# Optimization experiments

Measured on AMD Instinct MI355X. Metric: run time of the kernel, lower is better.

The kernel has to match this reference:

```python
import jax
import jax.numpy as jnp
from jax import lax
import numpy as np

D_MODEL = 2048
BATCH = 8
SEQ = 2048
DEPTH = 2

N_A_LAYERS = DEPTH // 2
N_B_LAYERS = DEPTH - N_A_LAYERS

DEEPNORM_ALPHA = (2 * DEPTH) ** 0.25
DEEPNORM_BETA = (8 * DEPTH) ** -0.25
LN_EPS = 1e-5
MACARON_WEIGHT = 0.5

D_FF = ((8 * D_MODEL // 3 + 255) // 256) * 256

RET_HEADS = 8
RET_QK_DIM = D_MODEL // RET_HEADS
RET_V_DIM = 2 * D_MODEL // RET_HEADS
RET_CHUNK = 128
RET_ROPE_BASE = 10000.0

NSA_HEADS = 16
NSA_KV_GROUPS = 4
NSA_HEAD_DIM = D_MODEL // NSA_HEADS
NSA_HEADS_PER_GROUP = NSA_HEADS // NSA_KV_GROUPS
CMP_BLOCK = 32
CMP_STRIDE = 16
CMP_HIDDEN = 4 * NSA_HEAD_DIM
SLC_BLOCK = 64
SLC_TOP = 8
WINDOW = 512
NSA_QUERY_BLOCK = 64
FORCE_BONUS = 1e4

ROPE_THETA = 500000.0
ROPE_DIMS = NSA_HEAD_DIM // 4

NEG_INF = -1e30


def layer_norm(x, g, b):
    xf = x.astype(jnp.float32)
    mu = jnp.mean(xf, axis=-1, keepdims=True)
    var = jnp.mean(jnp.square(xf - mu), axis=-1, keepdims=True)
    return ((xf - mu) * lax.rsqrt(var + LN_EPS) * g.astype(jnp.float32) + b.astype(jnp.float32)).astype(x.dtype)


def swiglu(x, w_in, w_out):
    a, u = jnp.split(x @ w_in, 2, axis=-1)
    return (jax.nn.silu(a) * u) @ w_out


def rotary(x, pos, rot_dims, theta):
    half = rot_dims // 2
    inv_freq = jnp.power(jnp.float32(theta), -jnp.arange(half, dtype=jnp.float32) / half)
    ang = pos.astype(jnp.float32)[:, None] * inv_freq[None, :]
    cos, sin = jnp.cos(ang), jnp.sin(ang)
    xf = x.astype(jnp.float32)
    x1, x2 = xf[..., :half], xf[..., half:rot_dims]
    out = jnp.concatenate([x1 * cos - x2 * sin, x2 * cos + x1 * sin, xf[..., rot_dims:]], axis=-1)
    return out.astype(x.dtype)


def retention(x, w_in, gn_g, gn_b, w_out):
    bsz, t_len, _ = x.shape
    h, dk, dv = RET_HEADS, RET_QK_DIM, RET_V_DIM
    proj = x @ w_in
    q, k, v, g = jnp.split(proj, [h * dk, 2 * h * dk, 2 * h * dk + h * dv], axis=-1)
    heads = lambda t, d: t.reshape(bsz, t_len, h, d).transpose(0, 2, 1, 3)
    pos = jnp.arange(t_len)
    q = rotary(heads(q, dk), pos, dk, RET_ROPE_BASE).astype(jnp.float32)
    k = rotary(heads(k, dk), pos, dk, RET_ROPE_BASE).astype(jnp.float32) * (dk ** -0.5)
    v = heads(v, dv).astype(jnp.float32)

    log_gamma = jnp.log(1.0 - jnp.power(2.0, -5.0 - jnp.arange(h, dtype=jnp.float32)))
    c = RET_CHUNK
    n_chunks = t_len // c
    idx = jnp.arange(c, dtype=jnp.float32)
    diff = idx[:, None] - idx[None, :]
    decay_inner = jnp.where(diff >= 0, jnp.exp(log_gamma[:, None, None] * jnp.maximum(diff, 0.0)), 0.0)
    xi = jnp.exp(log_gamma[:, None] * (idx + 1.0))[..., None]
    zeta = jnp.exp(log_gamma[:, None] * (c - 1.0 - idx))[..., None]
    gamma_c = jnp.exp(log_gamma * c)[:, None, None]

    chunk = lambda t: t.reshape(bsz, h, n_chunks, c, t.shape[-1]).transpose(2, 0, 1, 3, 4)

    def step(state, inp):
        qi, ki, vi = inp
        s = jnp.einsum('bhnd,bhmd->bhnm', qi, ki) * decay_inner
        inner = jnp.einsum('bhnm,bhmv->bhnv', s, vi)
        cross = jnp.einsum('bhnd,bhdv->bhnv', qi, state) * xi
        new_state = jnp.einsum('bhmd,bhmv->bhdv', ki * zeta, vi) + gamma_c * state
        return new_state, inner + cross

    state0 = jnp.zeros((bsz, h, dk, dv), jnp.float32)
    _, out = lax.scan(step, state0, (chunk(q), chunk(k), chunk(v)))
    out = out.transpose(1, 0, 3, 2, 4).reshape(bsz, t_len, h, dv)
    mu = jnp.mean(out, axis=-1, keepdims=True)
    var = jnp.mean(jnp.square(out - mu), axis=-1, keepdims=True)
    gn = (out - mu) * lax.rsqrt(var + LN_EPS)
    gn = gn.reshape(bsz, t_len, h * dv) * gn_g.astype(jnp.float32) + gn_b.astype(jnp.float32)
    y = jax.nn.silu(g.astype(jnp.float32)) * gn
    return y.astype(x.dtype) @ w_out


def nsa_shared_kv(h, kv_w, cmp_pos, cmp_w1, cmp_b1, cmp_w2):
    bsz, t_len, _ = h.shape
    g, hd = NSA_KV_GROUPS, NSA_HEAD_DIM
    kv = (h @ kv_w).reshape(bsz, t_len, 6, g, hd).transpose(2, 0, 3, 1, 4)
    n_cmp = (t_len - CMP_BLOCK) // CMP_STRIDE + 1
    blk = jnp.arange(n_cmp)[:, None] * CMP_STRIDE + jnp.arange(CMP_BLOCK)[None, :]
    blocks = kv[0:2][:, :, :, blk, :] + cmp_pos[:, None, None, None]
    flat = blocks.reshape(2, bsz, g, n_cmp, CMP_BLOCK * hd)
    hid = jax.nn.gelu(jnp.einsum('cbgnf,cfe->cbgne', flat, cmp_w1) + cmp_b1[:, None, None, None])
    comp = jnp.einsum('cbgne,ced->cbgnd', hid, cmp_w2)
    pos = jnp.arange(t_len)
    cmp_end = jnp.arange(n_cmp) * CMP_STRIDE + CMP_BLOCK - 1
    k_cmp = rotary(comp[0], cmp_end, ROPE_DIMS, ROPE_THETA)
    v_cmp = comp[1]
    k_slc = rotary(kv[2], pos, ROPE_DIMS, ROPE_THETA)
    k_win = rotary(kv[4], pos, ROPE_DIMS, ROPE_THETA)
    return (k_cmp, v_cmp, k_slc, kv[3], k_win, kv[5])


def overlap_matrix(t_len):
    n_cmp = (t_len - CMP_BLOCK) // CMP_STRIDE + 1
    n_slc = t_len // SLC_BLOCK
    cs = np.arange(n_cmp)[:, None] * CMP_STRIDE
    ss = np.arange(n_slc)[None, :] * SLC_BLOCK
    return jnp.asarray(((cs < ss + SLC_BLOCK) & (cs + CMP_BLOCK > ss)).astype(np.float32))


def nsa_attention(x, kvs, w_in, w_out):
    k_cmp, v_cmp, k_slc, v_slc, k_win, v_win = kvs
    bsz, t_len, _ = x.shape
    h, g, hg, hd = NSA_HEADS, NSA_KV_GROUPS, NSA_HEADS_PER_GROUP, NSA_HEAD_DIM
    proj = x @ w_in
    q = proj[..., :h * hd].reshape(bsz, t_len, g, hg, hd).transpose(0, 2, 3, 1, 4)
    gates = jax.nn.sigmoid(proj[..., h * hd:].astype(jnp.float32)).reshape(bsz, t_len, g, hg, 3).transpose(0, 2, 3, 1, 4)
    pos = jnp.arange(t_len)
    q = rotary(q, pos, ROPE_DIMS, ROPE_THETA) * (hd ** -0.5)

    n_cmp = k_cmp.shape[2]
    cmp_end = jnp.arange(n_cmp) * CMP_STRIDE + CMP_BLOCK - 1
    cmp_mask = cmp_end[None, :] <= pos[:, None]
    has_cmp = jnp.any(cmp_mask, axis=-1).astype(jnp.float32)[:, None]
    s_cmp = jnp.einsum('bgitd,bgnd->bgitn', q, k_cmp).astype(jnp.float32)
    p_cmp = jax.nn.softmax(jnp.where(cmp_mask, s_cmp, NEG_INF), axis=-1) * has_cmp
    o_cmp = jnp.einsum('bgitn,bgnd->bgitd', p_cmp.astype(v_cmp.dtype), v_cmp)

    n_slc = t_len // SLC_BLOCK
    top = min(SLC_TOP, n_slc)
    p_slc = jnp.einsum('bgitn,nj->bgtj', p_cmp, overlap_matrix(t_len))
    blk_ids = jnp.arange(n_slc)
    cur = pos // SLC_BLOCK
    valid = (blk_ids * SLC_BLOCK)[None, :] <= pos[:, None]
    forced = (blk_ids[None, :] == 0) | (blk_ids[None, :] == cur[:, None]) | (blk_ids[None, :] == cur[:, None] - 1)
    score = jnp.where(valid, p_slc + jnp.where(forced, FORCE_BONUS, 0.0), -1.0)
    _, sel_idx = lax.top_k(score, top)

    k_slc_blk = k_slc.reshape(bsz, g, n_slc, SLC_BLOCK, hd)
    v_slc_blk = v_slc.reshape(bsz, g, n_slc, SLC_BLOCK, hd)
    pad = ((0, 0), (0, 0), (WINDOW, 0), (0, 0))
    k_win_pad = jnp.pad(k_win, pad)
    v_win_pad = jnp.pad(v_win, pad)
    qb_len = NSA_QUERY_BLOCK
    n_qb = t_len // qb_len
    gather = jax.vmap(jax.vmap(lambda kb, ib: kb[ib]))

    def block_fn(qb):
        s0 = qb * qb_len
        q_b = lax.dynamic_slice_in_dim(q, s0, qb_len, axis=3)
        t_b = s0 + jnp.arange(qb_len)
        idx_b = lax.dynamic_slice_in_dim(sel_idx, s0, qb_len, axis=2)
        kg = gather(k_slc_blk, idx_b).reshape(bsz, g, qb_len, top * SLC_BLOCK, hd)
        vg = gather(v_slc_blk, idx_b).reshape(bsz, g, qb_len, top * SLC_BLOCK, hd)
        tok = (idx_b[..., None] * SLC_BLOCK + jnp.arange(SLC_BLOCK)).reshape(bsz, g, qb_len, top * SLC_BLOCK)
        m_slc = tok <= t_b[:, None]
        s = jnp.einsum('bgiqd,bgqkd->bgiqk', q_b, kg).astype(jnp.float32)
        p = jax.nn.softmax(jnp.where(m_slc[:, :, None], s, NEG_INF), axis=-1)
        o_s = jnp.einsum('bgiqk,bgqkd->bgiqd', p.astype(vg.dtype), vg)
        kw = lax.dynamic_slice_in_dim(k_win_pad, s0, WINDOW + qb_len, axis=2)
        vw = lax.dynamic_slice_in_dim(v_win_pad, s0, WINDOW + qb_len, axis=2)
        kpos = s0 - WINDOW + jnp.arange(WINDOW + qb_len)
        m_win = (kpos[None, :] >= 0) & (kpos[None, :] <= t_b[:, None]) & (kpos[None, :] > t_b[:, None] - WINDOW)
        sw = jnp.einsum('bgiqd,bgkd->bgiqk', q_b, kw).astype(jnp.float32)
        pw = jax.nn.softmax(jnp.where(m_win, sw, NEG_INF), axis=-1)
        o_w = jnp.einsum('bgiqk,bgkd->bgiqd', pw.astype(vw.dtype), vw)
        return o_s, o_w

    o_slc, o_win = lax.map(block_fn, jnp.arange(n_qb))
    o_slc = jnp.moveaxis(o_slc, 0, 3).reshape(bsz, g, hg, t_len, hd)
    o_win = jnp.moveaxis(o_win, 0, 3).reshape(bsz, g, hg, t_len, hd)

    o = gates[..., 0:1] * o_cmp + gates[..., 1:2] * o_slc + gates[..., 2:3] * o_win
    o = o.astype(x.dtype).transpose(0, 3, 1, 2, 4).reshape(bsz, t_len, h * hd)
    return o @ w_out


def setup_inputs(seed: int = 0) -> dict:
    key = jax.random.key(seed)
    ks = jax.random.split(key, 24)
    f32 = jnp.float32

    def w(k, shape, fan_in, scale=1.0):
        return jax.random.normal(k, shape, f32) * (scale * fan_in ** -0.5)

    ret_cols = 2 * RET_HEADS * RET_QK_DIM + 2 * RET_HEADS * RET_V_DIM
    nsa_cols = NSA_HEADS * NSA_HEAD_DIM + 3 * NSA_HEADS
    return {
        "x": jax.random.normal(ks[0], (BATCH, SEQ, D_MODEL), f32),
        "ln_g": 1.0 + 0.02 * jax.random.normal(ks[1], (DEPTH, 3, D_MODEL), f32),
        "ln_b": 0.02 * jax.random.normal(ks[2], (DEPTH, 3, D_MODEL), f32),
        "ffn1_w_in": w(ks[3], (DEPTH, D_MODEL, 2 * D_FF), D_MODEL),
        "ffn1_w_out": w(ks[4], (DEPTH, D_FF, D_MODEL), D_FF, DEEPNORM_BETA),
        "ffn2_w_in": w(ks[5], (DEPTH, D_MODEL, 2 * D_FF), D_MODEL),
        "ffn2_w_out": w(ks[6], (DEPTH, D_FF, D_MODEL), D_FF, DEEPNORM_BETA),
        "ret_w_in": w(ks[7], (N_A_LAYERS, D_MODEL, ret_cols), D_MODEL),
        "ret_gn_g": 1.0 + 0.02 * jax.random.normal(ks[8], (N_A_LAYERS, RET_HEADS * RET_V_DIM), f32),
# ... rest of the reference not shown
```

## Files before the change

kernel.hip:

```cpp
#include <hip/hip_runtime.h>
#include <hip/hip_cooperative_groups.h>
#include <cstdint>
#include <cstdio>
namespace cg = cooperative_groups;

#define LAS __attribute__((address_space(3)))
typedef unsigned short bf16_t;
typedef short bf16x8 __attribute__((ext_vector_type(8)));
typedef short s16x4 __attribute__((ext_vector_type(4)));
typedef float f32x4 __attribute__((ext_vector_type(4)));
typedef float f32x16 __attribute__((ext_vector_type(16)));
typedef unsigned u32x4 __attribute__((ext_vector_type(4)));
typedef unsigned u32x2 __attribute__((ext_vector_type(2)));
typedef LAS unsigned char* ldsp;

constexpr int BATCH = 8, T = 2048, D = 2048, M = BATCH * T, FF = 5632;
constexpr int RETC = 12288;
constexpr int KVC = 3072, NQC = 2304;
constexpr float ALPHA = 1.41421356237f, LN_EPS = 1e-5f;
constexpr float QSCALE = 0.08838834764831845f * 1.4426950408889634f;
constexpr int RC = 64;

constexpr size_t MiB = 1u << 20;
constexpr size_t W_FFN1_IN = 0;
constexpr size_t W_FFN1_OUT = W_FFN1_IN + (size_t)2 * FF * D * 2;
constexpr size_t W_FFN2_IN = W_FFN1_OUT + (size_t)D * FF * 2;
constexpr size_t W_FFN2_OUT = W_FFN2_IN + (size_t)2 * FF * D * 2;
constexpr size_t W_X0 = W_FFN2_OUT + (size_t)D * FF * 2;
constexpr size_t W_RET_IN = W_X0;
constexpr size_t W_RET_OUT = W_RET_IN + (size_t)RETC * D * 2;
constexpr size_t W_KV = W_RET_OUT + (size_t)D * 4096 * 2;
constexpr size_t W_CMP1 = W_KV + (size_t)KVC * D * 2;
constexpr size_t W_END0 = W_CMP1 + (size_t)1024 * 4096 * 2;
constexpr size_t W_NSA_Q = W_X0;
constexpr size_t W_NSA_OUT = W_NSA_Q + (size_t)NQC * D * 2;
constexpr size_t WS_XB = 216 * MiB;
constexpr size_t WS_KV = 280 * MiB;
constexpr size_t WS_R = 376 * MiB;
constexpr size_t WS_KC = 760 * MiB, WS_VC = 761 * MiB;
constexpr size_t WS_ROPE_R = 762 * MiB;
constexpr size_t WS_ROPE_N = 764 * MiB;
static_assert(W_END0 <= WS_XB, "weights region");
constexpr size_t R_H = 0;
constexpr size_t R_ACMP = 0;
constexpr size_t R_HC = 64 * MiB;
constexpr size_t R_QN = 0;
constexpr size_t R_O = 72 * MiB;

constexpr int LDS_BYTES = 135168;

__device__ __forceinline__ int opaque_tid() { int t = threadIdx.x; asm volatile("" : "+v"(t)); return t; }
__device__ __forceinline__ int rfl(int v) { return __builtin_amdgcn_readfirstlane(v); }
__device__ __forceinline__ unsigned f2bf(float f) { unsigned u = __builtin_bit_cast(unsigned, f); return (u + 0x7fffu + ((u >> 16) & 1u)) >> 16; }
__device__ __forceinline__ unsigned pk2(float lo, float hi) { unsigned r; asm volatile("v_cvt_pk_bf16_f32 %0, %1, %2" : "=v"(r) : "v"(lo), "v"(hi)); return r; }
__device__ __forceinline__ float bf2f(unsigned short b) { return __builtin_bit_cast(float, (unsigned)b << 16); }
__device__ __forceinline__ float bflo(unsigned w) { return __builtin_bit_cast(float, w << 16); }
__device__ __forceinline__ float bfhi(unsigned w) { return __builtin_bit_cast(float, w & 0xffff0000u); }
__device__ __forceinline__ float ex2(float x) { return __builtin_amdgcn_exp2f(x); }
__device__ __forceinline__ float siluf(float a) { return a * __builtin_amdgcn_rcpf(1.f + ex2(-1.4426950408889634f * a)); }
__device__ __forceinline__ float sigmf(float a) { return __builtin_amdgcn_rcpf(1.f + ex2(-1.4426950408889634f * a)); }
__device__ __forceinline__ float gelu_tanh(float x) {
    const float u = 0.7978845608028654f * (x + 0.044715f * x * x * x);
    const float e = ex2(2.8853900817779268f * u);
    const float th = 1.f - 2.f * __builtin_amdgcn_rcpf(e + 1.f);
    return 0.5f * x * (1.f + th);
}
__device__ __forceinline__ float wave_sum(float v) {
#pragma unroll
    for (int o = 1; o < 64; o <<= 1) v += __shfl_xor(v, o);
    return v;
}
__device__ __forceinline__ f32x4 mfma16(bf16x8 a, bf16x8 b, f32x4 c) { return __builtin_amdgcn_mfma_f32_16x16x32_bf16(a, b, c, 0, 0, 0); }
__device__ __forceinline__ f32x16 mfma32(bf16x8 a, bf16x8 b, f32x16 c) { return __builtin_amdgcn_mfma_f32_32x32x16_bf16(a, b, c, 0, 0, 0); }
typedef short v4i16_t __attribute__((ext_vector_type(4)));
__device__ __forceinline__ s16x4 trrd(ldsp p) { return __builtin_bit_cast(s16x4, __builtin_amdgcn_ds_read_tr16_b64_v4i16((LAS v4i16_t*)p)); }
__device__ __forceinline__ bf16x8 cat8(s16x4 lo, s16x4 hi) { return (bf16x8){lo[0], lo[1], lo[2], lo[3], hi[0], hi[1], hi[2], hi[3]}; }
__device__ __forceinline__ int vcu_of() { const int G = gridDim.x, bx = blockIdx.x; return (G % 8 == 0) ? (bx % 8) * (G / 8) + bx / 8 : bx; }

namespace pg8 {
constexpr int BM = 256, BK = 64, HALF = 128, HTB = HALF * BK * 2, STAGE_BYTES = 8 * HTB, NXCD = 8, WGM = 8;
__host__ __device__ __forceinline__ int lds_byte(int r, int c) { const int st = (r >> 4) * 2 + (c >> 5), rr = r & 15, cc = c & 31, ob = rr * 64 + cc * 2; return st * 1024 + (ob ^ (((ob >> 9) & 1) << 5)); }
__host__ __device__ __forceinline__ void stage_rc(int b, int& R, int& C) { const int st = b / 1024, sb = b % 1024, swz = sb ^ (((sb >> 9) & 1) << 5); R = (st >> 1) * 16 + swz / 64; C = (st & 1) * 32 + (swz % 64) / 2; }
__host__ __device__ __forceinline__ int perm32(int rho) { const int n = rho >> 4, i = rho & 15; return 8 * (i >> 2) + 4 * n + (i & 3); }
struct Unit { int pm, pn; };
struct Gemm { const bf16_t* A; const bf16_t* Bt; int M, N, K, lda; };
struct StaticOrder {
    int nM, nN, nwg, G, c;
    __device__ void init(int M_, int N_, int G_, int c_) { nM = M_ / BM; nN = N_ / BM; nwg = nM * nN; G = G_; c = c_; }
    __device__ bool next(int i, Unit& u) const {
        const long L = (long)i * G + c; if (L >= nwg) return false;
        int wgid = (int)L; { const int q = nwg / NXCD, r = nwg % NXCD, xcd = wgid % NXCD, off = wgid / NXCD; wgid = (xcd < r ? xcd * (q + 1) : r * (q + 1) + (xcd - r) * q) + off; }
        const int nig = WGM * nN, gid = wgid / nig, fm = gid * WGM, gsz = (nM - fm) < WGM ? (nM - fm) : WGM;
        u.pm = fm + ((wgid % nig) % gsz); u.pn = (wgid % nig) / gsz; return true;
    }
};
struct CmpOrder {
    int G, c;
    __device__ bool next(int i, Unit& u) const { const int L = i * G + c; if (L >= 64) return false; const int cc = L >> 5, r = L & 31; u.pm = cc * 16 + (r >> 1); u.pn = cc * 2 + (r & 1); return true; }
};

enum { EPI_SWIGLU = 0, EPI_RESID = 1, EPI_RET = 2, EPI_KV = 3, EPI_NSAQ = 4, EPI_CMP1 = 5 };
template <int MODE> struct Epi {
    static constexpr bool PERM = (MODE == EPI_SWIGLU || MODE == EPI_RET || MODE == EPI_CMP1);
    void* out; const float* src; int ldc; float alpha, beta; const float* tcos; const float* tsin;
    __device__ __forceinline__ void operator()(const f32x4 (&acc)[2][2][4][2], const Unit& u, int wr, int wc, int fr, int fq) const {
        if constexpr (MODE == EPI_SWIGLU) {
            bf16_t* O = (bf16_t*)out; const int col0 = u.pn * 128 + wc * 32 + 8 * fq;
#pragma unroll
            for (int ai = 0; ai < 2; ++ai)
#pragma unroll
                for (int m = 0; m < 4; ++m) {
                    const int row = u.pm * BM + ai * HALF + wr * 64 + m * 16 + fr;
                    const f32x4 a0 = acc[ai][0][m][0], a1 = acc[ai][0][m][1], u0 = acc[ai][1][m][0], u1 = acc[ai][1][m][1];
                    u32x4 w; w.x = pk2(siluf(a0[0]) * u0[0], siluf(a0[1]) * u0[1]); w.y = pk2(siluf(a0[2]) * u0[2], siluf(a0[3]) * u0[3]);
                    w.z = pk2(siluf(a1[0]) * u1[0], siluf(a1[1]) * u1[1]); w.w = pk2(siluf(a1[2]) * u1[2], siluf(a1[3]) * u1[3]);
                    *(u32x4*)(O + (size_t)row * ldc + col0) = w;
                }
        } else if constexpr (MODE == EPI_RESID) {
            float* Y = (float*)out; const int col0 = u.pn * BM + wc * 32 + 4 * fq;
#pragma unroll
            for (int ai = 0; ai < 2; ++ai)
#pragma unroll
                for (int m = 0; m < 4; ++m) {
                    const int row = u.pm * BM + ai * HALF + wr * 64 + m * 16 + fr; const size_t off = (size_t)row * ldc + col0;
#pragma unroll
                    for (int bj = 0; bj < 2; ++bj)
#pragma unroll
                        for (int n = 0; n < 2; ++n) { const f32x4 x = *(const f32x4*)(src + off + bj * HALF + n * 16); *(f32x4*)(Y + off + bj * HALF + n * 16) = x * alpha + acc[ai][bj][m][n] * beta; }
                    asm volatile("" ::: "memory");
                }
        } else if constexpr (MODE == EPI_RET) {
            bf16_t* O = (bf16_t*)out; const int colw = wc * 32 + 8 * fq;
            if (u.pn < 16) {
                const bool isk = u.pn >= 8; const int hh = u.pn & 7; const float l2g = __builtin_log2f(1.f - ex2(-5.f - (float)hh));
#pragma unroll
                for (int ai = 0; ai < 2; ++ai)
#pragma unroll
                    for (int m = 0; m < 4; ++m) {
// ... 23 lines not shown
            bool rope; float sc = 1.f;
            if constexpr (MODE == EPI_KV) { const int cidx = u.pn >> 1; rope = (cidx == 2 || cidx == 4) && wc == 0; }
            else { rope = (u.pn < 8) && wc == 0; sc = (u.pn < 8) ? alpha : 1.f; }
#pragma unroll
            for (int ai = 0; ai < 2; ++ai)
#pragma unroll
                for (int m = 0; m < 4; ++m) {
                    const int row = u.pm * BM + ai * HALF + wr * 64 + m * 16 + fr, pos = row & (T - 1);
                    f32x4 cs = (f32x4){1.f, 1.f, 1.f, 1.f}, sn = (f32x4){0.f, 0.f, 0.f, 0.f};
                    if (rope) { cs = *(const f32x4*)(tcos + pos * 16 + 4 * fq); sn = *(const f32x4*)(tsin + pos * 16 + 4 * fq); }
                    bf16_t* rp = O + (size_t)row * ldc + u.pn * BM + wc * 32 + 4 * fq;
#pragma unroll
                    for (int bj = 0; bj < 2; ++bj) { const f32x4 x1 = acc[ai][bj][m][0], x2 = acc[ai][bj][m][1];
                        const f32x4 o1 = (x1 * cs - x2 * sn) * sc, o2 = (x2 * cs + x1 * sn) * sc;
                        u32x2 w; w.x = pk2(o1[0], o1[1]); w.y = pk2(o1[2], o1[3]); *(u32x2*)(rp + bj * HALF) = w;
                        w.x = pk2(o2[0], o2[1]); w.y = pk2(o2[2], o2[3]); *(u32x2*)(rp + bj * HALF + 16) = w; }
                    asm volatile("" ::: "memory");
                }
        } else {
            bf16_t* O = (bf16_t*)out; const int colw = wc * 32 + 8 * fq;
#pragma unroll
            for (int ai = 0; ai < 2; ++ai)
#pragma unroll
                for (int m = 0; m < 4; ++m) {
                    const int row = u.pm * BM + ai * HALF + wr * 64 + m * 16 + fr; bf16_t* rp = O + (size_t)row * ldc + (u.pn & 1) * BM + colw;
#pragma unroll
                    for (int bj = 0; bj < 2; ++bj) { const float* bp = src + u.pn * BM + bj * HALF + colw; const f32x4 b0 = *(const f32x4*)bp, b1 = *(const f32x4*)(bp + 4);
                        const f32x4 v0 = acc[ai][bj][m][0] + b0, v1 = acc[ai][bj][m][1] + b1; u32x4 w;
                        w.x = pk2(gelu_tanh(v0[0]), gelu_tanh(v0[1])); w.y = pk2(gelu_tanh(v0[2]), gelu_tanh(v0[3])); w.z = pk2(gelu_tanh(v1[0]), gelu_tanh(v1[1])); w.w = pk2(gelu_tanh(v1[2]), gelu_tanh(v1[3]));
                        *(u32x4*)(rp + bj * HALF) = w; }
                    asm volatile("" ::: "memory");
                }
        }
    }
};

template <class Epi, class Sched>
__device__ __forceinline__ void gemm_phase(ldsp lds, const Gemm g, const Sched& S, const Epi& E) {
    const int tid = opaque_tid(), wid = __builtin_amdgcn_readfirstlane(tid >> 6), lane = tid & 63, wr = wid >> 2, wc = wid & 3, fr = lane & 15, fq = lane >> 4;
    const int K = g.K, nt = K / BK, lda = g.lda;
    unsigned voffA[2], voffB[2];
#pragma unroll
    for (int i = 0; i < 2; ++i) { int R, C; stage_rc(tid * 16 + i * 8192, R, C); const int Rb = Epi::PERM ? ((R & ~31) + perm32(R & 31)) : R;
        voffA[i] = (unsigned)(R * lda + C) * 2u; voffB[i] = (unsigned)(Rb * K + C) * 2u; }
    const size_t kstep = (size_t)(BK * 2);
    const size_t hstepA = (size_t)HALF * lda * 2, hstepB = (size_t)HALF * K * 2;
    const size_t tstepA = 2 * hstepA, tstepB = 2 * hstepB;
    const unsigned ldsw = (unsigned)wid * 1024u;
    const int aoff = lds_byte(wr * 64 + fr, fq * 8), boff = lds_byte(wc * 32 + fr, fq * 8);
#define PG8_SA(b, h) (((b) * 2 + (h)) * HTB)
#define PG8_SB(b, h) ((4 + (b) * 2 + (h)) * HTB)
#define PG8_STAGE(bufoff, gbase, voff) do { _Pragma("unroll") for (int _i = 0; _i < 2; ++_i) \
        __builtin_amdgcn_global_load_lds((const unsigned*)((const char*)(gbase) + (voff)[_i]), (LAS unsigned*)(lds + (bufoff) + ldsw + _i * 8192), 16, 0, 0); } while (0)
#define PG8_LDA(dst, b, h) do { _Pragma("unroll") for (int m = 0; m < 4; ++m) _Pragma("unroll") for (int k = 0; k < 2; ++k) dst[m][k] = *(const LAS bf16x8*)(lds + PG8_SA(b, h) + aoff + m * 2048 + k * 1024); } while (0)
#define PG8_LDB(dst, b, h) do { _Pragma("unroll") for (int n = 0; n < 2; ++n) _Pragma("unroll") for (int k = 0; k < 2; ++k) dst[n][k] = *(const LAS bf16x8*)(lds + PG8_SB(b, h) + boff + n * 2048 + k * 1024); } while (0)
#define PG8_MMA(ai, bj, At, Bt) do { __builtin_amdgcn_s_setprio(1); _Pragma("unroll") for (int m = 0; m < 4; ++m) _Pragma("unroll") for (int n = 0; n < 2; ++n) _Pragma("unroll") for (int k = 0; k < 2; ++k) \
        acc[ai][bj][m][n] = __builtin_amdgcn_mfma_f32_16x16x32_bf16(Bt[n][k], At[m][k], acc[ai][bj][m][n], 0, 0, 0); __builtin_amdgcn_s_setprio(0); } while (0)
#define PG8_WAIT_V(n) asm volatile("s_waitcnt vmcnt(" #n ")" ::: "memory")
#define PG8_WAIT_L(n) asm volatile("s_waitcnt lgkmcnt(" #n ")" ::: "memory")
#define PG8_BAR __builtin_amdgcn_s_barrier()
#define PG8_SCHED __builtin_amdgcn_sched_barrier(0)
    Unit cur, nxt; int ui = 0;
    if (!S.next(0, cur)) return;
    f32x4 acc[2][2][4][2];
#pragma unroll
    for (int a = 0; a < 2; ++a)
// ... 236 lines not shown
        for (int e0 = 0; e0 < 512; e0 += 8) {
            const u32x4 hv = *(const u32x4*)(hr + e0);
            const float hh[8] = {bflo(hv.x), bfhi(hv.x), bflo(hv.y), bfhi(hv.y), bflo(hv.z), bfhi(hv.z), bflo(hv.w), bfhi(hv.w)};
#pragma unroll
            for (int e = 0; e < 8; ++e)
#pragma unroll
                for (int i = 0; i < 8; ++i) acc[i] += hh[e] * w2[(size_t)(e0 + e) * 128 + 16 * i];
        }
        const int n = Rr & 127;
        if (c == 0) { const int pos = (16 * n + 31) & (T - 1); const float cs = ncos[pos * 16 + dq], sn = nsin[pos * 16 + dq]; const float x1 = acc[0], x2 = acc[1]; acc[0] = x1 * cs - x2 * sn; acc[1] = x2 * cs + x1 * sn; }
        bf16_t* o = (c == 0 ? Kc : Vc) + (size_t)Rr * 128 + dq;
#pragma unroll
        for (int i = 0; i < 8; ++i) o[16 * i] = (bf16_t)f2bf(acc[i]);
    }
}

constexpr int KSTR = 272;
__device__ __forceinline__ void load_tile64(ldsp dst, const bf16_t* src, int ld, int tid) {
#pragma unroll
    for (int i = 0; i < 2; ++i) { const int p = tid + 512 * i, r = p >> 4, ch = p & 15; const u32x4 v = *(const u32x4*)(src + (size_t)r * ld + ch * 8); *(LAS u32x4*)(dst + r * KSTR + ch * 16) = v; }
}
struct TileRegs { u32x4 k0, k1, v0, v1; };
__device__ __forceinline__ void tile_gload(TileRegs& r, const bf16_t* kp, const bf16_t* vp, int ld, int tid) {
    const int p0 = tid, p1 = tid + 512;
    r.k0 = *(const u32x4*)(kp + (size_t)(p0 >> 4) * ld + (p0 & 15) * 8); r.k1 = *(const u32x4*)(kp + (size_t)(p1 >> 4) * ld + (p1 & 15) * 8);
    r.v0 = *(const u32x4*)(vp + (size_t)(p0 >> 4) * ld + (p0 & 15) * 8); r.v1 = *(const u32x4*)(vp + (size_t)(p1 >> 4) * ld + (p1 & 15) * 8);
}
__device__ __forceinline__ void tile_lstore(ldsp Kt, ldsp Vt, const TileRegs& r, int tid) {
    const int p0 = tid, p1 = tid + 512;
    *(LAS u32x4*)(Kt + (p0 >> 4) * KSTR + (p0 & 15) * 16) = r.k0; *(LAS u32x4*)(Kt + (p1 >> 4) * KSTR + (p1 & 15) * 16) = r.k1;
    *(LAS u32x4*)(Vt + (p0 >> 4) * KSTR + (p0 & 15) * 16) = r.v0; *(LAS u32x4*)(Vt + (p1 >> 4) * KSTR + (p1 & 15) * 16) = r.v1;
}
__device__ __forceinline__ void attn_step(ldsp Kt, ldsp Vt, const bf16x8 (&qf)[8], float& mrow, float& lrow, f32x16 (&Oc)[4], int kp0, int t, int lo, bool en, int ql, int h5, int lane) {
    f32x16 s[2];
#pragma unroll
    for (int kb = 0; kb < 2; ++kb) { s[kb] = (f32x16){};
#pragma unroll
        for (int ks = 0; ks < 8; ++ks) { const bf16x8 a = *(const LAS bf16x8*)(Kt + (32 * kb + ql) * KSTR + (16 * ks + 8 * h5) * 2); s[kb] = mfma32(a, qf[ks], s[kb]); }
        __builtin_amdgcn_sched_barrier(0); }
    float mx = -1e30f;
    const int hiL = t - kp0 - 4 * h5, loL = lo - kp0 - 4 * h5;
#pragma unroll
    for (int kb = 0; kb < 2; ++kb)
#pragma unroll
        for (int r = 0; r < 16; ++r) { const int cr = 32 * kb + (r & 3) + 8 * (r >> 2); const bool v = en && cr <= hiL && cr > loL; s[kb][r] = v ? s[kb][r] : -1e30f; mx = fmaxf(mx, s[kb][r]); }
    mx = fmaxf(mx, __shfl_xor(mx, 32));
    const float mnew = fmaxf(mrow, mx), al = ex2(mrow - mnew); mrow = mnew;
    float ps = 0.f;
#pragma unroll
    for (int kb = 0; kb < 2; ++kb)
#pragma unroll
        for (int r = 0; r < 16; ++r) { const float p = s[kb][r] > -1e29f ? ex2(s[kb][r] - mnew) : 0.f; s[kb][r] = p; ps += p; }
    lrow = lrow * al + ps;
#pragma unroll
    for (int d = 0; d < 4; ++d) Oc[d] = Oc[d] * al;
    const int li = lane & 15, tq = li >> 2, tp = li & 3, gi = (lane >> 4) & 1;
#pragma unroll
    for (int kb = 0; kb < 2; ++kb)
#pragma unroll
        for (int sx = 0; sx < 2; ++sx) {
            u32x4 pw; pw.x = pk2(s[kb][8 * sx + 0], s[kb][8 * sx + 1]); pw.y = pk2(s[kb][8 * sx + 2], s[kb][8 * sx + 3]); pw.z = pk2(s[kb][8 * sx + 4], s[kb][8 * sx + 5]); pw.w = pk2(s[kb][8 * sx + 6], s[kb][8 * sx + 7]);
            const bf16x8 pf = __builtin_bit_cast(bf16x8, pw);
            const int kbase = 32 * kb + 16 * sx + 4 * h5;
#pragma unroll
            for (int d = 0; d < 4; ++d) { const int cb = 32 * d + 16 * gi + 4 * tp;
                const s16x4 lo4 = trrd(Vt + (kbase + tq) * KSTR + cb * 2), hi4 = trrd(Vt + (kbase + 8 + tq) * KSTR + cb * 2);
// ... 134 lines not shown
#pragma unroll
            for (int d = 0; d < 4; ++d)
#pragma unroll
                for (int rr = 0; rr < 4; ++rr) { u32x2 wv;
                    wv.x = pk2(bflo(Oa[d][2 * rr]) + Oc[d][4 * rr] * sc, bfhi(Oa[d][2 * rr]) + Oc[d][4 * rr + 1] * sc);
                    wv.y = pk2(bflo(Oa[d][2 * rr + 1]) + Oc[d][4 * rr + 2] * sc, bfhi(Oa[d][2 * rr + 1]) + Oc[d][4 * rr + 3] * sc);
                    *(u32x2*)(op + 32 * d + 8 * rr) = wv; }
        }
    }
    __syncthreads();
}

#ifndef COSF
#define COSF cosf
#define SINF sinf
#endif
#ifndef GMASK
#define GMASK 0xffff
#endif
constexpr int NPHASE = 26;
typedef const __attribute__((address_space(4))) Params* cparams_t;
__device__ __forceinline__ cparams_t kparams() { const __attribute__((address_space(4))) void* q = (const __attribute__((address_space(4))) void*)__builtin_amdgcn_kernarg_segment_ptr(); asm volatile("" : "+s"(q)); return (cparams_t)q; }
#define PHASE_BEGIN if (lo <= ph && ph < hi) { cparams_t pp = kparams(); unsigned char* ws = pp->ws; bf16_t* Xb = (bf16_t*)(ws + WS_XB); bf16_t* KVb = (bf16_t*)(ws + WS_KV); bf16_t* R = (bf16_t*)(ws + WS_R); bf16_t* Hb = (bf16_t*)(ws + WS_R + R_H); \
    float* rcos = (float*)(ws + WS_ROPE_R); float* rsin = rcos + 2048 * 128; float* ncos = (float*)(ws + WS_ROPE_N); float* nsin = ncos + 2048 * 16; (void)Xb; (void)KVb; (void)R; (void)Hb; (void)rcos; (void)rsin; (void)ncos; (void)nsin;
#define PHASE_END } if (lo <= ph && ph + 1 < hi) grid.sync(); ++ph;

template <int layer> __device__ __forceinline__ void run_layer(ldsp lds, cg::grid_group& grid, const int lo, const int hi, int& ph, const int G) {
        PHASE_BEGIN
            pg8::Gemm g{Xb, (const bf16_t*)(ws + W_FFN1_IN), M, 2 * FF, D, D}; pg8::StaticOrder S; S.init(M, 2 * FF, G, (int)blockIdx.x);
            pg8::Epi<pg8::EPI_SWIGLU> E{Hb, nullptr, FF, 0.f, 0.f, nullptr, nullptr};
            if (GMASK & (1 << 0)) pg8::gemm_phase(lds, g, S, E);
        PHASE_END
        PHASE_BEGIN
            pg8::Gemm g{Hb, (const bf16_t*)(ws + W_FFN1_OUT), M, D, FF, FF}; pg8::StaticOrder S; S.init(M, D, G, (int)blockIdx.x);
            pg8::Epi<pg8::EPI_RESID> E{pp->out, layer == 0 ? pp->x : pp->out, D, ALPHA, 0.5f, nullptr, nullptr};
            if (GMASK & (1 << 1)) pg8::gemm_phase(lds, g, S, E);
        PHASE_END
        PHASE_BEGIN
            ln_phase(pp->out, pp->out, Xb, pp->ln_g + layer * 3 * D, pp->ln_b + layer * 3 * D);
        PHASE_END
        if constexpr (layer == 0) {
            PHASE_BEGIN
                pg8::Gemm g{Xb, (const bf16_t*)(ws + W_RET_IN), M, RETC, D, D}; pg8::StaticOrder S; S.init(M, RETC, G, (int)blockIdx.x);
                pg8::Epi<pg8::EPI_RET> E{R, nullptr, RETC, 0.f, 0.f, rcos, rsin};
                if (GMASK & (1 << 2)) pg8::gemm_phase(lds, g, S, E);
            PHASE_END
            PHASE_BEGIN
#ifndef SKIP_RET
                ret_phase(lds, R);
#endif
            PHASE_END
            PHASE_BEGIN
                gn_phase(R, pp->gn_g, pp->gn_b);
            PHASE_END
            PHASE_BEGIN
                pg8::Gemm g{R + 8192, (const bf16_t*)(ws + W_RET_OUT), M, D, 4096, RETC}; pg8::StaticOrder S; S.init(M, D, G, (int)blockIdx.x);
                pg8::Epi<pg8::EPI_RESID> E{pp->out, pp->out, D, ALPHA, 1.0f, nullptr, nullptr};
                if (GMASK & (1 << 3)) pg8::gemm_phase(lds, g, S, E);
            PHASE_END
        } else {
            PHASE_BEGIN
                pg8::Gemm g{Xb, (const bf16_t*)(ws + W_NSA_Q), M, NQC, D, D}; pg8::StaticOrder S; S.init(M, NQC, G, (int)blockIdx.x);
                pg8::Epi<pg8::EPI_NSAQ> E{(bf16_t*)(ws + WS_R + R_QN), nullptr, NQC, QSCALE, 0.f, ncos, nsin};
                if (GMASK & (1 << 4)) pg8::gemm_phase(lds, g, S, E);
            PHASE_END
            PHASE_BEGIN
#ifndef SKIP_NSA
                nsa_phase(lds, (const bf16_t*)(ws + WS_R + R_QN), KVb, (const bf16_t*)(ws + WS_KC), (const bf16_t*)(ws + WS_VC), (bf16_t*)(ws + WS_R + R_O));
#endif
            PHASE_END
            PHASE_BEGIN
            PHASE_END
            PHASE_BEGIN
                pg8::Gemm g{(const bf16_t*)(ws + WS_R + R_O), (const bf16_t*)(ws + W_NSA_OUT), M, D, D, D}; pg8::StaticOrder S; S.init(M, D, G, (int)blockIdx.x);
                pg8::Epi<pg8::EPI_RESID> E{pp->out, pp->out, D, ALPHA, 1.0f, nullptr, nullptr};
                if (GMASK & (1 << 5)) pg8::gemm_phase(lds, g, S, E);
            PHASE_END
        }
        PHASE_BEGIN
            ln_phase(pp->out, pp->out, Xb, pp->ln_g + layer * 3 * D + D, pp->ln_b + layer * 3 * D + D);
        PHASE_END
        PHASE_BEGIN
            pg8::Gemm g{Xb, (const bf16_t*)(ws + W_FFN2_IN), M, 2 * FF, D, D}; pg8::StaticOrder S; S.init(M, 2 * FF, G, (int)blockIdx.x);
            pg8::Epi<pg8::EPI_SWIGLU> E{Hb, nullptr, FF, 0.f, 0.f, nullptr, nullptr};
            if (GMASK & (1 << 6)) pg8::gemm_phase(lds, g, S, E);
        PHASE_END
        PHASE_BEGIN
            pg8::Gemm g{Hb, (const bf16_t*)(ws + W_FFN2_OUT), M, D, FF, FF}; pg8::StaticOrder S; S.init(M, D, G, (int)blockIdx.x);
            pg8::Epi<pg8::EPI_RESID> E{pp->out, pp->out, D, ALPHA, 0.5f, nullptr, nullptr};
            if (GMASK & (1 << 7)) pg8::gemm_phase(lds, g, S, E);
        PHASE_END
        PHASE_BEGIN
            ln_phase(pp->out, pp->out, Xb, pp->ln_g + layer * 3 * D + 2 * D, pp->ln_b + layer * 3 * D + 2 * D);
        PHASE_END
        if constexpr (layer == 0) {
            PHASE_BEGIN
                pg8::Gemm g{Xb, (const bf16_t*)(ws + W_KV), M, KVC, D, D}; pg8::StaticOrder S; S.init(M, KVC, G, (int)blockIdx.x);
                pg8::Epi<pg8::EPI_KV> E{KVb, nullptr, KVC, 1.f, 0.f, ncos, nsin};
                if (GMASK & (1 << 8)) pg8::gemm_phase(lds, g, S, E);
            PHASE_END
            PHASE_BEGIN
                cmp_gather_phase(KVb, pp->cmp_pos, (bf16_t*)(ws + WS_R + R_ACMP));
            PHASE_END
            PHASE_BEGIN
                if (blockIdx.x < 64) {
                pg8::Gemm g{(const bf16_t*)(ws + WS_R + R_ACMP), (const bf16_t*)(ws + W_CMP1), 8192, 1024, 4096, 4096}; pg8::CmpOrder S{G, (int)blockIdx.x};
                pg8::Epi<pg8::EPI_CMP1> E{(bf16_t*)(ws + WS_R + R_HC), pp->cmp_b1, 512, 0.f, 0.f, nullptr, nullptr};
                pg8::gemm_phase(lds, g, S, E);
                } else {
                const int gw = ((int)blockIdx.x - 64) * 8 + rfl((int)threadIdx.x >> 6), NGW = (G - 64) * 8;
                convert_part(lds, pp->ffn1_in + (size_t)D * 2 * FF, D, 2 * FF, 2 * FF, 1, (bf16_t*)(ws + W_FFN1_IN), gw, NGW);
                convert_part(lds, pp->ffn1_out + (size_t)FF * D, FF, D, D, 0, (bf16_t*)(ws + W_FFN1_OUT), gw, NGW);
                convert_part(lds, pp->ffn2_in + (size_t)D * 2 * FF, D, 2 * FF, 2 * FF, 1, (bf16_t*)(ws + W_FFN2_IN), gw, NGW);
                convert_part(lds, pp->ffn2_out + (size_t)FF * D, FF, D, D, 0, (bf16_t*)(ws + W_FFN2_OUT), gw, NGW);
                convert_part(lds, pp->nsa_q, D, 2096, NQC, 0, (bf16_t*)(ws + W_NSA_Q), gw, NGW);
                convert_part(lds, pp->nsa_out, D, D, D, 0, (bf16_t*)(ws + W_NSA_OUT), gw, NGW);
                }
            PHASE_END
            PHASE_BEGIN
                cmp2_phase((const bf16_t*)(ws + WS_R + R_HC), pp->cmp_w2, ncos, nsin, (bf16_t*)(ws + WS_KC), (bf16_t*)(ws + WS_VC));
            PHASE_END
        }
    }

__global__ void __launch_bounds__(512, 2) yoco_fwd(Params p) {
    extern __shared__ __attribute__((aligned(16))) unsigned char lds_raw[];
    ldsp lds = (ldsp)lds_raw;
    cg::grid_group grid = cg::this_grid();
    const int G = gridDim.x;
    const int lo = p.ph_lo, hi = p.ph_hi;
    int ph = 0;
    PHASE_BEGIN
        convert_one(lds, pp->ffn1_in, D, 2 * FF, 2 * FF, 1, (bf16_t*)(ws + W_FFN1_IN));
        convert_one(lds, pp->ffn1_out, FF, D, D, 0, (bf16_t*)(ws + W_FFN1_OUT));
        convert_one(lds, pp->ffn2_in, D, 2 * FF, 2 * FF, 1, (bf16_t*)(ws + W_FFN2_IN));
        convert_one(lds, pp->ffn2_out, FF, D, D, 0, (bf16_t*)(ws + W_FFN2_OUT));
        convert_one(lds, pp->ret_in, D, RETC, RETC, 0, (bf16_t*)(ws + W_RET_IN));
        convert_one(lds, pp->ret_out, 4096, D, D, 0, (bf16_t*)(ws + W_RET_OUT));
        convert_one(lds, pp->kv_w, D, KVC, KVC, 0, (bf16_t*)(ws + W_KV));
        convert_one(lds, pp->cmp_w1, 4096, 512, 512, 0, (bf16_t*)(ws + W_CMP1));
        convert_one(lds, pp->cmp_w1 + (size_t)4096 * 512, 4096, 512, 512, 0, (bf16_t*)(ws + W_CMP1) + (size_t)512 * 4096);
        const size_t gt = (size_t)blockIdx.x * 512 + threadIdx.x, NT = (size_t)G * 512;
        for (size_t i = gt; i < (size_t)2048 * 128; i += NT) { const int pos = (int)(i >> 7), f = (int)(i & 127); const float inv = powf(10000.f, -(float)f / 128.f); const float ang = (float)pos * inv; rcos[i] = COSF(ang); rsin[i] = SINF(ang); }
        for (size_t i = gt; i < (size_t)2048 * 16; i += NT) { const int pos = (int)(i >> 4), f = (int)(i & 15); const float inv = powf(500000.f, -(float)f / 16.f); const float ang = (float)pos * inv; ncos[i] = COSF(ang); nsin[i] = SINF(ang); }
        for (size_t i = gt; i < (size_t)M * D / 8; i += NT) { const f32x4 a = *(const f32x4*)(pp->x + i * 8), b2 = *(const f32x4*)(pp->x + i * 8 + 4); u32x4 w; w.x = pk2(a[0], a[1]); w.y = pk2(a[2], a[3]); w.z = pk2(b2[0], b2[1]); w.w = pk2(b2[2], b2[3]); *(u32x4*)(Xb + i * 8) = w; }
    PHASE_END

    run_layer<0>(lds, grid, lo, hi, ph, G);
    run_layer<1>(lds, grid, lo, hi, ph, G);
#undef PHASE_BEGIN
#undef PHASE_END
}

#ifndef N_LAUNCH_MODE
#define N_LAUNCH_MODE 1
#endif
extern "C" void kernel_launch(void* const* d_in, const int* in_sizes, int n_in, void* d_out, int out_size, void* d_ws, size_t ws_size, hipStream_t stream) {
    static int inited = 0;
    if (!inited) { (void)hipFuncSetAttribute((const void*)yoco_fwd, hipFuncAttributeMaxDynamicSharedMemorySize, LDS_BYTES); inited = 1; }
    Params p{};
    p.x = (const float*)d_in[0]; p.ln_g = (const float*)d_in[1]; p.ln_b = (const float*)d_in[2];
    p.ffn1_in = (const float*)d_in[3]; p.ffn1_out = (const float*)d_in[4]; p.ffn2_in = (const float*)d_in[5]; p.ffn2_out = (const float*)d_in[6];
    p.ret_in = (const float*)d_in[7]; p.gn_g = (const float*)d_in[8]; p.gn_b = (const float*)d_in[9]; p.ret_out = (const float*)d_in[10];
    p.kv_w = (const float*)d_in[11]; p.cmp_pos = (const float*)d_in[12]; p.cmp_w1 = (const float*)d_in[13]; p.cmp_b1 = (const float*)d_in[14]; p.cmp_w2 = (const float*)d_in[15];
    p.nsa_q = (const float*)d_in[16]; p.nsa_out = (const float*)d_in[17];
    p.out = (float*)d_out; p.ws = (unsigned char*)d_ws;
#if N_LAUNCH_MODE == 1
    p.ph_lo = 0; p.ph_hi = 64;
    void* args[] = {&p};
    hipError_t e = hipLaunchCooperativeKernel((const void*)yoco_fwd, dim3(256), dim3(512), args, LDS_BYTES, stream);
    if (e != hipSuccess) fprintf(stderr, "cooperative launch failed: %s\n", hipGetErrorString(e));
#else
    for (int ph = 0; ph < 32; ++ph) { p.ph_lo = ph; p.ph_hi = ph + 1; hipLaunchKernelGGL(yoco_fwd, dim3(256), dim3(512), LDS_BYTES, stream, p); }
#endif
}
// ... 1 lines not shown
```

Baseline: 7.304 ms.

## Fuse DeepNorm LayerNorm into residual GEMM epilogues via cross-workgroup row statistics

Replaces each residual-projection GEMM followed by a separate LayerNorm phase with a single GEMM whose epilogue computes per-tile row mean/variance, publishes partial statistics to a global buffer, waits on a per-row-block atomic counter until all 8 column tiles arrive, then normalizes and writes both fp32 and bf16 outputs. This removes a grid-wide barrier and a full re-read/write pass of the activation per sub-layer. It relies on a fixed static tile assignment (LnOrder, assumes grid of 256) with spin-waiting, which risks stalls or a fallback timeout if the grid differs. It also adds an early exit in the attention step when no lane is enabled.

Result: faster. 6.954 ms (-4.8%).

```diff
diff --git a/kernel.hip b/kernel.hip
--- a/kernel.hip
+++ b/kernel.hip
@@ -40,6 +40,8 @@
 constexpr size_t WS_KC = 760 * MiB, WS_VC = 761 * MiB;
 constexpr size_t WS_ROPE_R = 762 * MiB;
 constexpr size_t WS_ROPE_N = 764 * MiB;
+constexpr size_t WS_CNT = 765 * MiB;
+constexpr size_t WS_XBUF = 766 * MiB;
 static_assert(W_END0 <= WS_XB, "weights region");
 constexpr size_t R_H = 0;
 constexpr size_t R_ACMP = 0;
@@ -47,7 +49,7 @@
 constexpr size_t R_QN = 0;
 constexpr size_t R_O = 72 * MiB;
 
-constexpr int LDS_BYTES = 135168;
+constexpr int LDS_BYTES = 143360;
 
 __device__ __forceinline__ int opaque_tid() { int t = threadIdx.x; asm volatile("" : "+v"(t)); return t; }
 __device__ __forceinline__ int rfl(int v) { return __builtin_amdgcn_readfirstlane(v); }
@@ -103,7 +105,7 @@
 template <int MODE> struct Epi {
     static constexpr bool PERM = (MODE == EPI_SWIGLU || MODE == EPI_RET || MODE == EPI_CMP1);
     void* out; const float* src; int ldc; float alpha, beta; const float* tcos; const float* tsin;
-    __device__ __forceinline__ void operator()(const f32x4 (&acc)[2][2][4][2], const Unit& u, int wr, int wc, int fr, int fq) const {
+    __device__ __forceinline__ void operator()(f32x4 (&acc)[2][2][4][2], const Unit& u, int wr, int wc, int fr, int fq) const {
         if constexpr (MODE == EPI_SWIGLU) {
             bf16_t* O = (bf16_t*)out; const int col0 = u.pn * 128 + wc * 32 + 8 * fq;
 #pragma unroll
@@ -193,6 +195,96 @@
                     asm volatile("" ::: "memory");
                 }
         }
+    }
+};
+
+struct LnOrder {
+    int vcu;
+    __device__ bool next(int i, Unit& u) const { if (i >= 2) return false; u.pm = 32 * i + (vcu >> 3); u.pn = vcu & 7; return true; }
+};
+struct EpiLN {
+    static constexpr bool PERM = false;
+    float* dst; const float* src; bf16_t* xb; const float* g; const float* b; float alpha, beta;
+    unsigned long long* xbuf; unsigned* cnt; ldsp xl; int live;
+    __device__ __forceinline__ void operator()(f32x4 (&acc)[2][2][4][2], const Unit& u, int wr, int wc, int fr_in, int fq_in) const {
+        typedef float f32x2v __attribute__((ext_vector_type(2)));
+        int tid = threadIdx.x; asm volatile("" : "+v"(tid));
+        const int wid = rfl(tid >> 6), lane = tid & 63, fr = lane & 15, fq = lane >> 4; (void)fr_in; (void)fq_in;
+        LAS f32x2v* P = (LAS f32x2v*)xl; LAS f32x2v* S = (LAS f32x2v*)(xl + 8192);
+        const int col0 = u.pn * BM + wc * 32 + 4 * fq;
+#pragma unroll
+        for (int ai = 0; ai < 2; ++ai)
+#pragma unroll
+            for (int m = 0; m < 4; ++m) { const size_t off = (size_t)(u.pm * BM + ai * HALF + wr * 64 + m * 16 + fr) * D + col0;
+#pragma unroll
+                for (int bj = 0; bj < 2; ++bj)
+#pragma unroll
+                    for (int n = 0; n < 2; ++n) { const f32x4 x = *(const f32x4*)(src + off + bj * HALF + n * 16); acc[ai][bj][m][n] = x * alpha + acc[ai][bj][m][n] * beta; }
+                asm volatile("" : "+v"(acc[ai][0][m][0]), "+v"(acc[ai][0][m][1]), "+v"(acc[ai][1][m][0]), "+v"(acc[ai][1][m][1]));
+                asm volatile("" ::: "memory"); }
+#pragma unroll
+        for (int ai = 0; ai < 2; ++ai)
+#pragma unroll
+            for (int m = 0; m < 4; ++m) {
+                float sm = 0.f;
+#pragma unroll
+                for (int bj = 0; bj < 2; ++bj)
+#pragma unroll
+                    for (int n = 0; n < 2; ++n) { const f32x4 x = acc[ai][bj][m][n]; sm += (x[0] + x[1]) + (x[2] + x[3]); }
+                sm += __shfl_xor(sm, 16); sm += __shfl_xor(sm, 32);
+                const float mw = sm * (1.0f / 64.0f); float q = 0.f;
+#pragma unroll
+                for (int bj = 0; bj < 2; ++bj)
+#pragma unroll
+                    for (int n = 0; n < 2; ++n) { const f32x4 d = acc[ai][bj][m][n] - mw; q += (d[0] * d[0] + d[1] * d[1]) + (d[2] * d[2] + d[3] * d[3]); }
+                q += __shfl_xor(q, 16); q += __shfl_xor(q, 32);
+                if (fq == 0) P[(ai * HALF + wr * 64 + m * 16 + fr) * 4 + wc] = (f32x2v){mw, q};
+            }
+        asm volatile("s_waitcnt lgkmcnt(0)" ::: "memory"); __builtin_amdgcn_s_barrier(); asm volatile("" ::: "memory");
+        const int row = wid * 32 + (lane & 31);
+        if (lane < 32) {
+            const f32x2v a = P[row * 4 + 0], bq = P[row * 4 + 1], c = P[row * 4 + 2], d = P[row * 4 + 3];
+            const float mt = (a.x + bq.x + c.x + d.x) * 0.25f;
+            const float da = a.x - mt, db = bq.x - mt, dc = c.x - mt, dd = d.x - mt;
+            const float m2 = (a.y + bq.y) + (c.y + d.y) + 64.0f * ((da * da + db * db) + (dc * dc + dd * dd));
+            unsigned long long* slot = xbuf + ((size_t)(u.pm * BM + row) * 8 + u.pn);
+            __hip_atomic_store(slot, ((unsigned long long)__float_as_uint(m2) << 32) | __float_as_uint(mt), __ATOMIC_RELAXED, __HIP_MEMORY_SCOPE_AGENT);
+        }
+        asm volatile("s_waitcnt vmcnt(0)" ::: "memory");
+        if (lane == 0) __hip_atomic_fetch_add(cnt + 64 * u.pm, 1u, __ATOMIC_RELAXED, __HIP_MEMORY_SCOPE_AGENT);
+        if (wid == 0) {
+            unsigned spins = 0;
+            while (live) {
+                if ((unsigned)__builtin_amdgcn_readfirstlane(__hip_atomic_load(cnt + 64 * u.pm, __ATOMIC_RELAXED, __HIP_MEMORY_SCOPE_AGENT)) >= 64u) break;
+                if (++spins > (1u << 22)) break;
+                __builtin_amdgcn_s_sleep(2);
+            }
+            __builtin_amdgcn_fence(__ATOMIC_ACQUIRE, "agent");
+        }
+        asm volatile("s_waitcnt vmcnt(0) lgkmcnt(0)" ::: "memory"); __builtin_amdgcn_s_barrier(); asm volatile("" ::: "memory");
+        if (lane < 32) {
+            const unsigned long long* slot = xbuf + (size_t)(u.pm * BM + row) * 8; float mt[8], m2[8]; float ms = 0.f;
+#pragma unroll
+            for (int t = 0; t < 8; ++t) { const unsigned long long w = __hip_atomic_load(slot + t, __ATOMIC_RELAXED, __HIP_MEMORY_SCOPE_AGENT); mt[t] = __uint_as_float((unsigned)w); m2[t] = __uint_as_float((unsigned)(w >> 32)); ms += mt[t]; }
+            const float mean = ms * 0.125f; float q = 0.f;
+#pragma unroll
+            for (int t = 0; t < 8; ++t) { const float dm = mt[t] - mean; q += m2[t] + 256.0f * dm * dm; }
+            S[row] = (f32x2v){mean, 1.0f / sqrtf(q * (1.0f / 2048.0f) + LN_EPS)};
+        }
+        asm volatile("s_waitcnt lgkmcnt(0)" ::: "memory"); __builtin_amdgcn_s_barrier(); asm volatile("" ::: "memory");
+        int col5 = col0; asm volatile("" : "+v"(col5));
+#pragma unroll
+        for (int bj = 0; bj < 2; ++bj)
+#pragma unroll
+            for (int n = 0; n < 2; ++n) { const f32x4 gv = *(const f32x4*)(g + col5 + bj * HALF + n * 16), bv = *(const f32x4*)(b + col5 + bj * HALF + n * 16);
+#pragma unroll
+                for (int ai = 0; ai < 2; ++ai)
+#pragma unroll
+                    for (int m = 0; m < 4; ++m) { const int r = ai * HALF + wr * 64 + m * 16 + fr; const f32x2v sr = S[r]; const size_t off = (size_t)(u.pm * BM + r) * D + col5 + bj * HALF + n * 16;
+                        const f32x4 o = (acc[ai][bj][m][n] - sr.x) * sr.y * gv + bv; *(f32x4*)(dst + off) = o;
+                        u32x2 w; w.x = pk2(o[0], o[1]); w.y = pk2(o[2], o[3]); *(u32x2*)(xb + off) = w; }
+                asm volatile("" ::: "memory"); }
+        asm volatile("s_waitcnt lgkmcnt(0)" ::: "memory"); __builtin_amdgcn_s_barrier(); asm volatile("" ::: "memory");
     }
 };
 
@@ -495,6 +587,7 @@
     *(LAS u32x4*)(Vt + (p0 >> 4) * KSTR + (p0 & 15) * 16) = r.v0; *(LAS u32x4*)(Vt + (p1 >> 4) * KSTR + (p1 & 15) * 16) = r.v1;
 }
 __device__ __forceinline__ void attn_step(ldsp Kt, ldsp Vt, const bf16x8 (&qf)[8], float& mrow, float& lrow, f32x16 (&Oc)[4], int kp0, int t, int lo, bool en, int ql, int h5, int lane) {
+    if (__builtin_amdgcn_ballot_w64(en) == 0ull) return;
     f32x16 s[2];
 #pragma unroll
     for (int kb = 0; kb < 2; ++kb) { s[kb] = (f32x16){};
@@ -695,12 +788,9 @@
             if (GMASK & (1 << 0)) pg8::gemm_phase(lds, g, S, E);
         PHASE_END
         PHASE_BEGIN
-            pg8::Gemm g{Hb, (const bf16_t*)(ws + W_FFN1_OUT), M, D, FF, FF}; pg8::StaticOrder S; S.init(M, D, G, (int)blockIdx.x);
-            pg8::Epi<pg8::EPI_RESID> E{pp->out, layer == 0 ? pp->x : pp->out, D, ALPHA, 0.5f, nullptr, nullptr};
-            if (GMASK & (1 << 1)) pg8::gemm_phase(lds, g, S, E);
-        PHASE_END
-        PHASE_BEGIN
-            ln_phase(pp->out, pp->out, Xb, pp->ln_g + layer * 3 * D, pp->ln_b + layer * 3 * D);
+            pg8::Gemm g{Hb, (const bf16_t*)(ws + W_FFN1_OUT), M, D, FF, FF}; pg8::LnOrder S{vcu_of()};
+            pg8::EpiLN E{pp->out, layer == 0 ? pp->x : pp->out, Xb, pp->ln_g + (layer * 3 + 0) * D, pp->ln_b + (layer * 3 + 0) * D, ALPHA, 0.5f, (unsigned long long*)(ws + WS_XBUF), (unsigned*)(ws + WS_CNT) + (layer * 3 + 0) * 4096, lds + 131072, G == 256 ? 1 : 0};
+            pg8::gemm_phase(lds, g, S, E);
         PHASE_END
         if constexpr (layer == 0) {
             PHASE_BEGIN
@@ -717,9 +807,9 @@
                 gn_phase(R, pp->gn_g, pp->gn_b);
             PHASE_END
             PHASE_BEGIN
-                pg8::Gemm g{R + 8192, (const bf16_t*)(ws + W_RET_OUT), M, D, 4096, RETC}; pg8::StaticOrder S; S.init(M, D, G, (int)blockIdx.x);
-                pg8::Epi<pg8::EPI_RESID> E{pp->out, pp->out, D, ALPHA, 1.0f, nullptr, nullptr};
-                if (GMASK & (1 << 3)) pg8::gemm_phase(lds, g, S, E);
+                pg8::Gemm g{R + 8192, (const bf16_t*)(ws + W_RET_OUT), M, D, 4096, RETC}; pg8::LnOrder S{vcu_of()};
+            pg8::EpiLN E{pp->out, pp->out, Xb, pp->ln_g + (layer * 3 + 1) * D, pp->ln_b + (layer * 3 + 1) * D, ALPHA, 1.0f, (unsigned long long*)(ws + WS_XBUF), (unsigned*)(ws + WS_CNT) + (layer * 3 + 1) * 4096, lds + 131072, G == 256 ? 1 : 0};
+            pg8::gemm_phase(lds, g, S, E);
             PHASE_END
         } else {
             PHASE_BEGIN
@@ -733,28 +823,20 @@
 #endif
             PHASE_END
             PHASE_BEGIN
-            PHASE_END
-            PHASE_BEGIN
-                pg8::Gemm g{(const bf16_t*)(ws + WS_R + R_O), (const bf16_t*)(ws + W_NSA_OUT), M, D, D, D}; pg8::StaticOrder S; S.init(M, D, G, (int)blockIdx.x);
-                pg8::Epi<pg8::EPI_RESID> E{pp->out, pp->out, D, ALPHA, 1.0f, nullptr, nullptr};
-                if (GMASK & (1 << 5)) pg8::gemm_phase(lds, g, S, E);
-            PHASE_END
-        }
-        PHASE_BEGIN
-            ln_phase(pp->out, pp->out, Xb, pp->ln_g + layer * 3 * D + D, pp->ln_b + layer * 3 * D + D);
-        PHASE_END
+                pg8::Gemm g{(const bf16_t*)(ws + WS_R + R_O), (const bf16_t*)(ws + W_NSA_OUT), M, D, D, D}; pg8::LnOrder S{vcu_of()};
+            pg8::EpiLN E{pp->out, pp->out, Xb, pp->ln_g + (layer * 3 + 1) * D, pp->ln_b + (layer * 3 + 1) * D, ALPHA, 1.0f, (unsigned long long*)(ws + WS_XBUF), (unsigned*)(ws + WS_CNT) + (layer * 3 + 1) * 4096, lds + 131072, G == 256 ? 1 : 0};
+            pg8::gemm_phase(lds, g, S, E);
+            PHASE_END
+        }
         PHASE_BEGIN
             pg8::Gemm g{Xb, (const bf16_t*)(ws + W_FFN2_IN), M, 2 * FF, D, D}; pg8::StaticOrder S; S.init(M, 2 * FF, G, (int)blockIdx.x);
             pg8::Epi<pg8::EPI_SWIGLU> E{Hb, nullptr, FF, 0.f, 0.f, nullptr, nullptr};
             if (GMASK & (1 << 6)) pg8::gemm_phase(lds, g, S, E);
         PHASE_END
         PHASE_BEGIN
-            pg8::Gemm g{Hb, (const bf16_t*)(ws + W_FFN2_OUT), M, D, FF, FF}; pg8::StaticOrder S; S.init(M, D, G, (int)blockIdx.x);
-            pg8::Epi<pg8::EPI_RESID> E{pp->out, pp->out, D, ALPHA, 0.5f, nullptr, nullptr};
-            if (GMASK & (1 << 7)) pg8::gemm_phase(lds, g, S, E);
-        PHASE_END
-        PHASE_BEGIN
-            ln_phase(pp->out, pp->out, Xb, pp->ln_g + layer * 3 * D + 2 * D, pp->ln_b + layer * 3 * D + 2 * D);
+            pg8::Gemm g{Hb, (const bf16_t*)(ws + W_FFN2_OUT), M, D, FF, FF}; pg8::LnOrder S{vcu_of()};
+            pg8::EpiLN E{pp->out, pp->out, Xb, pp->ln_g + (layer * 3 + 2) * D, pp->ln_b + (layer * 3 + 2) * D, ALPHA, 0.5f, (unsigned long long*)(ws + WS_XBUF), (unsigned*)(ws + WS_CNT) + (layer * 3 + 2) * 4096, lds + 131072, G == 256 ? 1 : 0};
+            pg8::gemm_phase(lds, g, S, E);
         PHASE_END
         if constexpr (layer == 0) {
             PHASE_BEGIN
@@ -804,6 +886,7 @@
         convert_one(lds, pp->cmp_w1, 4096, 512, 512, 0, (bf16_t*)(ws + W_CMP1));
         convert_one(lds, pp->cmp_w1 + (size_t)4096 * 512, 4096, 512, 512, 0, (bf16_t*)(ws + W_CMP1) + (size_t)512 * 4096);
         const size_t gt = (size_t)blockIdx.x * 512 + threadIdx.x, NT = (size_t)G * 512;
+        for (size_t i = gt; i < (size_t)6 * 4096; i += NT) ((unsigned*)(ws + WS_CNT))[i] = 0u;
         for (size_t i = gt; i < (size_t)2048 * 128; i += NT) { const int pos = (int)(i >> 7), f = (int)(i & 127); const float inv = powf(10000.f, -(float)f / 128.f); const float ang = (float)pos * inv; rcos[i] = COSF(ang); rsin[i] = SINF(ang); }
         for (size_t i = gt; i < (size_t)2048 * 16; i += NT) { const int pos = (int)(i >> 4), f = (int)(i & 15); const float inv = powf(500000.f, -(float)f / 16.f); const float ang = (float)pos * inv; ncos[i] = COSF(ang); nsin[i] = SINF(ang); }
         for (size_t i = gt; i < (size_t)M * D / 8; i += NT) { const f32x4 a = *(const f32x4*)(pp->x + i * 8), b2 = *(const f32x4*)(pp->x + i * 8 + 4); u32x4 w; w.x = pk2(a[0], a[1]); w.y = pk2(a[2], a[3]); w.z = pk2(b2[0], b2[1]); w.w = pk2(b2[2], b2[3]); *(u32x4*)(Xb + i * 8) = w; }
```
